# Optimization experiments

Measured on AMD Instinct MI355X. Metric: run time of the kernel, lower is better.

## Reference

```python
import math
import jax
import jax.numpy as jnp
from jax import lax

D_MODEL = 1024
BATCH = 8
SEQ = 2048
DEPTH = 4
DEC_BATCH = 32
DEC_SEQ = 4
PAST_LEN = 8192
PAGE_SIZE = 128

N_MIXERS = 3
N_SSD = (DEPTH + 2) // 3
N_SWA = (DEPTH + 1) // 3
N_DIFF = DEPTH // 3

D_FF = -((-8 * D_MODEL) // (3 * 256)) * 256

SSM_EXPAND = 2
D_INNER = SSM_EXPAND * D_MODEL
SSM_HEAD_DIM = 64
SSM_HEADS = D_INNER // SSM_HEAD_DIM
SSM_GROUPS = 4
D_STATE = 128
CONV_W = 4
CONV_DIM = D_INNER + 2 * SSM_GROUPS * D_STATE
SSM_IN_DIM = 2 * D_INNER + 2 * SSM_GROUPS * D_STATE + SSM_HEADS
SSD_CHUNK = 128

HEAD_DIM = 64
N_ATTN_HEADS = 12
NUM_BUCKETS = 32
MAX_DISTANCE = 2048

SWA_GROUPS = ((128, 1), (512, 4), (2048, 16))
SWA_HEADS_PER_GROUP = N_ATTN_HEADS // len(SWA_GROUPS)

DIFF_KV_HEADS = 4
DIFF_REP = N_ATTN_HEADS // DIFF_KV_HEADS
DIFF_V_DIM = 2 * HEAD_DIM
DIFF_QKV_DIM = N_ATTN_HEADS * 2 * HEAD_DIM + DIFF_KV_HEADS * 2 * HEAD_DIM + DIFF_KV_HEADS * DIFF_V_DIM
Q_BLOCK = 128

EPS = 1e-6


def rmsnorm(x, g):
    xf = x.astype(jnp.float32)
    y = xf * lax.rsqrt(jnp.mean(xf * xf, axis=-1, keepdims=True) + EPS)
    return (y * g.astype(jnp.float32)).astype(x.dtype)


def rel_bucket(dist):
    max_exact = NUM_BUCKETS // 2
    d = jnp.maximum(dist, 0)
    df = jnp.maximum(d, 1).astype(jnp.float32)
    large = max_exact + (jnp.log(df / max_exact) / math.log(MAX_DISTANCE / max_exact)
                         * (NUM_BUCKETS - max_exact)).astype(jnp.int32)
    return jnp.where(d < max_exact, d, jnp.minimum(large, NUM_BUCKETS - 1))


def swiglu(h, w_in, w_out):
    g, u = jnp.split(h @ w_in, 2, axis=-1)
    return (jax.nn.silu(g) * u) @ w_out


def segsum(a):
    t = a.shape[-1]
    cs = jnp.cumsum(a, axis=-1)
    diff = cs[..., :, None] - cs[..., None, :]
    return jnp.where(jnp.tril(jnp.ones((t, t), bool)), diff, -jnp.inf)


def ssd_scan(x, dt, a, b, c, h0):
    bt, L, H, P = x.shape
    G, N = b.shape[-2:]
    R = H // G
    q = SSD_CHUNK if L % SSD_CHUNK == 0 else L
    nc = L // q
    xdt = (x * dt[..., None]).reshape(bt, nc, q, G, R, P)
    adt = jnp.transpose((dt * a).reshape(bt, nc, q, G, R), (0, 1, 3, 4, 2))
    b = b.reshape(bt, nc, q, G, N)
    c = c.reshape(bt, nc, q, G, N)
    a_cum = jnp.cumsum(adt, axis=-1)
    cb = jnp.einsum('bcign,bcjgn->bcgij', c, b)
    w = cb[:, :, :, None] * jnp.exp(segsum(adt))
    y_diag = jnp.einsum('bcgrij,bcjgrp->bcigrp', w, xdt)
    decay_states = jnp.exp(a_cum[..., -1:] - a_cum)
    states = jnp.einsum('bcjgn,bcgrj,bcjgrp->bcgrpn', b, decay_states, xdt)
    states = jnp.concatenate([h0.reshape(bt, 1, G, R, P, N), states], axis=1)
    chunk_a = jnp.pad(jnp.transpose(a_cum[..., -1], (0, 2, 3, 1)), ((0, 0), (0, 0), (0, 0), (1, 0)))
    new_states = jnp.einsum('bgrzc,bcgrpn->bzgrpn', jnp.exp(segsum(chunk_a)), states)
    y_off = jnp.einsum('bcign,bcgrpn,bcgri->bcigrp', c, new_states[:, :-1], jnp.exp(a_cum))
    y = (y_diag + y_off).reshape(bt, L, H, P)
    return y, new_states[:, -1].reshape(bt, H, P, N)


def ssd_mixer(h, conv_state, ssm_state, w_in, conv_w, conv_b, dt_bias, a_log, d_skip, norm_g, w_out):
    f32 = jnp.float32
    bt, L, _ = h.shape
    z, xbc, dt = jnp.split(h @ w_in, [D_INNER, D_INNER + CONV_DIM], axis=-1)
    ext = jnp.concatenate([conv_state.astype(xbc.dtype), xbc], axis=1)
    conv = conv_b + sum(ext[:, k:k + L] * conv_w[k] for k in range(CONV_W))
    new_conv = ext[:, L:]
    xs, bs, cs = jnp.split(jax.nn.silu(conv), [D_INNER, D_INNER + SSM_GROUPS * D_STATE], axis=-1)
    xh = xs.reshape(bt, L, SSM_HEADS, SSM_HEAD_DIM).astype(f32)
    dtf = jax.nn.softplus(dt.astype(f32) + dt_bias.astype(f32))
    a = -jnp.exp(a_log.astype(f32))
    y, new_state = ssd_scan(xh, dtf, a,
                            bs.reshape(bt, L, SSM_GROUPS, D_STATE).astype(f32),
                            cs.reshape(bt, L, SSM_GROUPS, D_STATE).astype(f32),
                            ssm_state.astype(f32))
    y = y + xh * d_skip.astype(f32)[:, None]
    gated = (y.reshape(bt, L, D_INNER) * jax.nn.silu(z.astype(f32))).reshape(bt, L, SSM_GROUPS, D_INNER // SSM_GROUPS)
    y = rmsnorm(gated, norm_g.reshape(SSM_GROUPS, D_INNER // SSM_GROUPS)).reshape(bt, L, D_INNER)
    return y.astype(h.dtype) @ w_out, new_conv, new_state.astype(ssm_state.dtype)


def swa_project(h, w_qkv, q_norm, k_norm):
    bt, L, _ = h.shape
    q, k, v = jnp.split(h @ w_qkv, 3, axis=-1)
    shape = (bt, L, N_ATTN_HEADS, HEAD_DIM)
    return rmsnorm(q.reshape(shape), q_norm), rmsnorm(k.reshape(shape), k_norm), v.reshape(shape)


def _to_classes(t, dil, blk, lp):
    bt, L = t.shape[:2]
    rest = t.shape[2:]
    t = jnp.pad(t, [(0, 0), (0, lp - L)] + [(0, 0)] * len(rest))
    t = jnp.moveaxis(t.reshape((bt, lp // dil, dil) + rest), 2, 1)
    return t.reshape((bt, dil, lp // (dil * blk), blk) + rest)


def _from_classes(t, L):
    bt, dil, nb, blk = t.shape[:4]
    rest = t.shape[4:]
    t = jnp.moveaxis(t.reshape((bt, dil, nb * blk) + rest), 1, 2)
    return t.reshape((bt, nb * blk * dil) + rest)[:, :L]


def _with_prev(t):
    prev = jnp.concatenate([jnp.zeros_like(t[:, :, :1]), t[:, :, :-1]], axis=2)
    return jnp.concatenate([prev, t], axis=3)


def dilated_group_prompt(q, k, v, bias_tab, win, dil):
    f32 = jnp.float32
    L = q.shape[1]
    steps = win // dil
    blk = steps
    span = dil * blk
    lp = -(-L // span) * span
    nb = lp // span
    qb = _to_classes(q, dil, blk, lp)
    kk = _with_prev(_to_classes(k, dil, blk, lp))
    vv = _with_prev(_to_classes(v, dil, blk, lp))
    s = jnp.einsum('bcnihd,bcnjhd->bcnhij', qb, kk).astype(f32) * (HEAD_DIM ** -0.5)
    i = jnp.arange(blk)[:, None]
    j = jnp.arange(2 * blk)[None, :]
    step = blk + i - j
    bias = bias_tab[rel_bucket(jnp.clip(step, 0, steps) * dil)].astype(f32)
    s = s + jnp.transpose(bias, (2, 0, 1))
    key_sub = jnp.arange(nb)[:, None, None] * blk + j[None] - blk
    valid = (step >= 0)[None] & (step <= steps)[None] & (key_sub >= 0)
    s = jnp.where(valid[None, None, :, None], s, -jnp.inf)
    lse = jax.nn.logsumexp(s, axis=-1)
    p = jnp.exp(s - lse[..., None])
    o = jnp.einsum('bcnhij,bcnjhd->bcnihd', p, vv.astype(f32))
    return _from_classes(o, L), _from_classes(jnp.swapaxes(lse, -1, -2), L)


def dilated_group_sample(q, k, v, buf, bias_tab, win, dil):
    f32 = jnp.float32
    T = q.shape[1]
    lb = buf.shape[1]
    k_ext = jnp.concatenate([buf[:, :, 0], k.astype(buf.dtype)], axis=1)
    v_ext = jnp.concatenate([buf[:, :, 1], v.astype(buf.dtype)], axis=1)
    steps = win // dil
    n = jnp.arange(steps + 1)
    idx = lb + jnp.arange(T)[:, None] - n[None, :] * dil
    valid = idx >= 0
    idx = jnp.maximum(idx, 0)
    kg = k_ext[:, idx]
    vg = v_ext[:, idx]
    s = jnp.einsum('bthd,btnhd->bthn', q, kg).astype(f32) * (HEAD_DIM ** -0.5)
    s = s + bias_tab[rel_bucket(n * dil)].astype(f32).T
    s = jnp.where(valid[:, None, :], s, -jnp.inf)
    lse = jax.nn.logsumexp(s, axis=-1)
    p = jnp.exp(s - lse[..., None])
    o = jnp.einsum('bthn,btnhd->bthd', p, vg.astype(f32))
    keep = min(win, lb + T)
    new_buf = jnp.concatenate([buf, jnp.stack([k, v], axis=2).astype(buf.dtype)], axis=1)[:, lb + T - keep:]
    return o, lse, new_buf


def swa_combine(outs, lses, w_out):
    alpha = jax.nn.softmax(jnp.stack(lses, axis=0), axis=0)
    o = jnp.concatenate([alpha[g][..., None] * outs[g] for g in range(len(outs))], axis=2)
    bt, L = o.shape[:2]
    return o.reshape(bt, L, -1).astype(w_out.dtype) @ w_out


def swa_prompt(h, w_qkv, q_norm, k_norm, w_out, rel_bias):
    q, k, v = swa_project(h, w_qkv, q_norm, k_norm)
    L = h.shape[1]
    outs, lses, bufs = [], [], []
    for g, (win, dil) in enumerate(SWA_GROUPS):
        sl = slice(g * SWA_HEADS_PER_GROUP, (g + 1) * SWA_HEADS_PER_GROUP)
        o, lse = dilated_group_prompt(q[:, :, sl], k[:, :, sl], v[:, :, sl], rel_bias[:, sl], win, dil)
        outs.append(o)
        lses.append(lse)
        keep = min(win, L)
        bufs.append(jnp.stack([k[:, L - keep:, sl], v[:, L - keep:, sl]], axis=2))
    return swa_combine(outs, lses, w_out), bufs


def swa_sample(h, bufs, w_qkv, q_norm, k_norm, w_out, rel_bias):
    q, k, v = swa_project(h, w_qkv, q_norm, k_norm)
    outs, lses, new_bufs = [], [], []
    for g, (win, dil) in enumerate(SWA_GROUPS):
        sl = slice(g * SWA_HEADS_PER_GROUP, (g + 1) * SWA_HEADS_PER_GROUP)
        o, lse, nbuf = dilated_group_sample(q[:, :, sl], k[:, :, sl], v[:, :, sl], bufs[g], rel_bias[:, sl], win, dil)
        outs.append(o)
        lses.append(lse)
        new_bufs.append(nbuf)
    return swa_combine(outs, lses, w_out), new_bufs


def diff_project(h, w_qkv, q_norm, k_norm):
    bt, L, _ = h.shape
    q, k, v = jnp.split(h @ w_qkv, [N_ATTN_HEADS * 2 * HEAD_DIM, (N_ATTN_HEADS + DIFF_KV_HEADS) * 2 * HEAD_DIM], axis=-1)
    q = rmsnorm(q.reshape(bt, L, DIFF_KV_HEADS, DIFF_REP, 2, HEAD_DIM), q_norm)
    k = rmsnorm(k.reshape(bt, L, DIFF_KV_HEADS, 2, HEAD_DIM), k_norm)
    return q, k, v.reshape(bt, L, DIFF_KV_HEADS, DIFF_V_DIM)


def diff_lambda_value(lam_p, lam_init):
    lp = lam_p.astype(jnp.float32)
    return jnp.exp(jnp.sum(lp[0] * lp[1])) - jnp.exp(jnp.sum(lp[2] * lp[3])) + lam_init


def diff_attend(q, k, v, q_pos, k_pos, lam, rel_bias):
    f32 = jnp.float32
    tq, tk = q.shape[1], k.shape[1]
    s = jnp.einsum('bigrmd,bjgmd->bgrmij', q, k).astype(f32) * (HEAD_DIM ** -0.5)
    dist = q_pos[:, None] - k_pos[None, :]
    bias = rel_bias[rel_bucket(dist)].astype(f32).reshape(tq, tk, DIFF_KV_HEADS, DIFF_REP)
# ... rest of the reference not shown
```

## Files before the change

kernel.hip:

```cpp
#include <hip/hip_runtime.h>
#include <cstdio>
#include <cstdint>
#ifndef MK_PER_PHASE
#define MK_PER_PHASE 0
#endif
#ifndef REP_PRO
#define REP_PRO 1
#endif
#ifndef REP_SCAN
#define REP_SCAN 1
#endif
#ifndef REP_FFIN
#define REP_FFIN 1
#endif
#ifndef REP_SWA
#define REP_SWA 1
#endif
#ifndef REP_DATT
#define REP_DATT 1
#endif
#ifndef REP_DSMP
#define REP_DSMP 1
#endif
#ifndef REP_SCANP
// ... 798 lines not shown
        int tidS = tid; asm volatile("" : "+v"(tidS));
        const int lane = tidS & 63, wave = __builtin_amdgcn_readfirstlane(tidS >> 6), G = gridDim.x;
        LAS float* bc = (LAS float*)lds + wave * 1024;
        __syncthreads();
        for (int rep = 0; rep < REP_SCANS; ++rep)
        for (int task = wave * G + (int)blockIdx.x; task < NBS * 32; task += NWAVES * G) {
            const int b = task >> 5, h = task & 31, g = h >> 3, rb = MP + b * TS;
            f32x4 H[32];
            { const f32x4* sp = (const f32x4*)(sst + ((size_t)((b * 32 + h) * 64 + lane)) * 128);
#pragma unroll
              for (int q = 0; q < 32; ++q) H[q] = sp[q]; }
            float xv[4], zv[4], dtv[4];
            {
                int cch[5] = {h * 64 + lane, 2048 + g * 128 + lane, 2048 + g * 128 + 64 + lane, 2560 + g * 128 + lane, 2560 + g * 128 + 64 + lane};
#pragma unroll
                for (int ci = 0; ci < 5; ++ci) { const int cc = cch[ci];
                    float in[7];
#pragma unroll
                    for (int k = 0; k < 3; ++k) in[k] = cst[(size_t)(b * 3 + k) * CONVD + cc];
#pragma unroll
                    for (int k = 0; k < 4; ++k) in[3 + k] = bf2f(ZX[(size_t)(rb + k) * ZXW + 2048 + cc]);
                    const float w0 = convw[cc], w1 = convw[CONVD + cc], w2 = convw[2 * CONVD + cc], w3 = convw[3 * CONVD + cc], bs = convb[cc];
#pragma unroll
                    for (int tt = 0; tt < 4; ++tt) { const float v = silu_f(bs + w0 * in[tt] + w1 * in[tt + 1] + w2 * in[tt + 2] + w3 * in[tt + 3]);
                        if (ci == 0) xv[tt] = v; else bc[tt * 256 + (ci - 1) * 64 + lane] = v; }
                }
#pragma unroll
                for (int tt = 0; tt < 4; ++tt) { zv[tt] = bf2f(ZX[(size_t)(rb + tt) * ZXW + h * 64 + lane]); dtv[tt] = DT[(size_t)(rb + tt) * 32 + h]; }
            }
            LDS_WAIT(); __builtin_amdgcn_wave_barrier();
            const float a = -__expf(alog[h]), Dh = dsk[h];
#pragma unroll
            for (int tt = 0; tt < 4; ++tt) {
                const float dt = dtv[tt], dA = __expf(dt * a), dtx = dt * xv[tt];
                const LAS f32x4* Bp = (const LAS f32x4*)(bc + tt * 256); const LAS f32x4* Cp = Bp + 32;
                float y0 = 0.f, y1 = 0.f;
#pragma unroll
                for (int q = 0; q < 32; ++q) { const f32x4 bb = Bp[q], cq = Cp[q];
                    H[q] = H[q] * dA + bb * dtx;
                    y0 += cq[0] * H[q][0] + cq[1] * H[q][1]; y1 += cq[2] * H[q][2] + cq[3] * H[q][3]; }
                const float y = (y0 + y1) + Dh * xv[tt];
                YG[(size_t)(rb + tt) * DIN + h * 64 + lane] = (bf16)f2bf(y * silu_f(zv[tt]));
            }
            { f32x4* so = (f32x4*)(out + O_SSM_S + li * (NBS * 32 * 8192) + ((size_t)((b * 32 + h) * 64 + lane)) * 128);
#pragma unroll
              for (int q = 0; q < 32; ++q) so[q] = H[q]; }
            LDS_WAIT(); __builtin_amdgcn_wave_barrier();
        }
        __syncthreads();
    }
}

__device__ __forceinline__ int pi32_pos0(int tb8) { return ((tb8 >> 2) << 5) + 16 * (tb8 & 1) + 4 * ((tb8 >> 1) & 1); }
__device__ __forceinline__ void ssd_prepass_phase(const Args& A, int li) {
    int tid = threadIdx.x; asm volatile("" : "+v"(tid));
    const int lane = tid & 63, wave = __builtin_amdgcn_readfirstlane(tid >> 6);
    const int gw = blockIdx.x * NWAVES + wave, ngw = gridDim.x * NWAVES, gt = blockIdx.x * NTHR + tid, ngt = gridDim.x * NTHR;
    const bf16* ZX = (const bf16*)(A.ws + WS_ZX); const float* DT = (const float*)(A.ws + WS_DT);
    bf16* BC = (bf16*)(A.ws + WS_BC); bf16* BT = (bf16*)(A.ws + WS_BT); f32x4* SC = (f32x4*)(A.ws + WS_SC);
    const float* convw = (const float*)A.in[I_CONVW] + li * 4 * CONVD; const float* convb = (const float*)A.in[I_CONVB] + li * CONVD;
    const float* alog = (const float*)A.in[I_ALOG] + li * 32;
    for (int task = gt; task < NBP * 128 * 1024; task += ngt) {
        const int ch = task & 1023, tb = (task >> 10) & 127, b = task >> 17, cc = 2048 + ch, t0 = tb * 16;
        const float w0 = convw[cc], w1 = convw[CONVD + cc], w2 = convw[2 * CONVD + cc], w3 = convw[3 * CONVD + cc], bs = convb[cc];
        float v[19];
#pragma unroll
        for (int k = 0; k < 19; ++k) { const int t = t0 - 3 + k; v[k] = (t >= 0) ? bf2f(ZX[(size_t)(b * SEQ + t) * ZXW + 2048 + cc]) : 0.f; }
        float o[16];
#pragma unroll
        for (int e = 0; e < 16; ++e) { o[e] = silu_f(bs + w0 * v[e] + w1 * v[e + 1] + w2 * v[e + 2] + w3 * v[e + 3]); BC[(size_t)(b * SEQ + t0 + e) * 1024 + ch] = (bf16)f2bf(o[e]); }
        if (ch < 512) { const int g = ch >> 7, n = ch & 127; bf16* rowp = BT + (size_t)((b * 4 + g) * 128 + n) * SEQ + (t0 & ~63);
#pragma unroll
            for (int hb = 0; hb < 2; ++hb) { bf16* row = rowp + pi32_pos0((2 * tb + hb) & 7);
                v2u a; a.x = pk2(o[8 * hb + 0], o[8 * hb + 1]); a.y = pk2(o[8 * hb + 2], o[8 * hb + 3]); v2u c2; c2.x = pk2(o[8 * hb + 4], o[8 * hb + 5]); c2.y = pk2(o[8 * hb + 6], o[8 * hb + 7]);
                *(v2u*)row = a; *(v2u*)(row + 8) = c2; } }
    }
    for (int task = gw; task < NBP * 32 * 32; task += ngw) {
        const int h = task & 31, ck = (task >> 5) & 31, b = task >> 10, row = b * SEQ + ck * 64 + lane;
        const float dt = DT[(size_t)row * 32 + h], a = -__expf(alog[h]);
        float x = dt * a;
#pragma unroll
        for (int o = 1; o < 64; o <<= 1) { const float y = __shfl_up(x, o); if (lane >= o) x += y; }
        const float tot = __shfl(x, 63);
        SC[(size_t)row * 32 + h] = (f32x4){x, dt, dt * __expf(tot - x), __expf(x)};
    }
}


namespace ssdk { constexpr int PX = 144, PC = 272;
    constexpr int XST = 0, XSW = XST + 64 * PX, CM = XSW + 64 * PX, BM = CM + 64 * PC, BMT = BM + 64 * PC, HB = BMT + 128 * PX, SCL = HB + 64 * PC; }
template <int NJ>
__device__ __forceinline__ void ssd_stage1(LAS unsigned char* lds, const pg8::bf16x8 (&cf)[4], const LAS float* cumL, const LAS float* dtL, int r, int c, float Dh, pg8::bf16x8 (&wf)[2]) {
    constexpr int it = NJ - 1;
    f32x4 g4[4];
#pragma unroll
    for (int jt = 0; jt < 4; ++jt) g4[jt] = (f32x4){0.f, 0.f, 0.f, 0.f};
#pragma unroll
    for (int kh = 0; kh < 2; ++kh) {
        pg8::bf16x8 bfr[NJ][2];
#pragma unroll
        for (int jt = 0; jt < NJ; ++jt)
#pragma unroll
            for (int k2 = 0; k2 < 2; ++k2) bfr[jt][k2] = *(const LAS pg8::bf16x8*)(lds + ssdk::BM + (16 * jt + r) * ssdk::PC + (32 * (2 * kh + k2) + 8 * c) * 2);
        __builtin_amdgcn_sched_barrier(0);
#pragma unroll
        for (int k2 = 0; k2 < 2; ++k2)
#pragma unroll
            for (int jt = 0; jt < NJ; ++jt) g4[jt] = __builtin_amdgcn_mfma_f32_16x16x32_bf16(bfr[jt][k2], cf[2 * kh + k2], g4[jt], 0, 0, 0);
        __builtin_amdgcn_sched_barrier(0);
    }
    f32x4 cj[NJ], dj[NJ];
#pragma unroll
    for (int jt = 0; jt < NJ; ++jt) { cj[jt] = *(const LAS f32x4*)(cumL + 16 * jt + 4 * c); dj[jt] = *(const LAS f32x4*)(dtL + 16 * jt + 4 * c); }
    const float ci = cumL[16 * it + r];
#pragma unroll
    for (int jt = 0; jt < NJ; ++jt)
#pragma unroll
        for (int q = 0; q < 4; ++q) {
            float wv = g4[jt][q] * __expf(ci - cj[jt][q]) * dj[jt][q];
            if (jt == it) { const int jl = 4 * c + q; wv = (jl <= r) ? wv : 0.f; if (jl == r) wv += Dh; }
            g4[jt][q] = wv; }
#pragma unroll
    for (int kk = 0; kk < 2; ++kk) { v4u w; w.x = pk2(g4[2 * kk][0], g4[2 * kk][1]); w.y = pk2(g4[2 * kk][2], g4[2 * kk][3]); w.z = pk2(g4[2 * kk + 1][0], g4[2 * kk + 1][1]); w.w = pk2(g4[2 * kk + 1][2], g4[2 * kk + 1][3]);
        wf[kk] = __builtin_bit_cast(pg8::bf16x8, w); }
}

__device__ __forceinline__ void ssd_prompt_unit(const Args& A, LAS unsigned char* lds, int li, int b, int h) {
    const int tid = threadIdx.x, lane = tid & 63, wave = __builtin_amdgcn_readfirstlane(tid >> 6);
// ... 312 lines not shown
__device__ __forceinline__ float diff_lambda(const float* lp, int lane, float lam_init) {
    const float s1 = wave_sum(lp[lane] * lp[64 + lane]), s2 = wave_sum(lp[128 + lane] * lp[192 + lane]);
    return __expf(s1) - __expf(s2) + lam_init;
}

__device__ __forceinline__ void diff_attn_prompt_phase(const Args& A, LAS unsigned char* lds, float lam_init) {
    const int tid = threadIdx.x, lane = tid & 63, wave = __builtin_amdgcn_readfirstlane(tid >> 6);
    const int gw = blockIdx.x * NWAVES + wave, ngw = gridDim.x * NWAVES;
    LAS float* pw = (LAS float*)lds + wave * 128;
    const bf16* QD = (const bf16*)(A.ws + WS_QD); const bf16* KD = (const bf16*)(A.ws + WS_KD); const bf16* VD = (const bf16*)(A.ws + WS_VD); bf16* AOD = (bf16*)(A.ws + WS_AOD);
    const float* relb = (const float*)A.in[I_RELB]; const float* onorm = (const float*)A.in[I_DON];
    const float lam = diff_lambda((const float*)A.in[I_DLAM], lane, lam_init);
    const float on0 = onorm[2 * lane], on1 = onorm[2 * lane + 1];
    for (int it = gw; it < NBP * 12 * SEQ; it += ngw) {
        const int hb = it % 96, i = it / 96; const int b = hb / 12, h = hb - b * 12, g = h / 3;
        const int row = b * SEQ + i;
        v4u q0[8], q1[8];
#pragma unroll
        for (int k = 0; k < 8; ++k) { q0[k] = ((const v4u*)(QD + (size_t)row * DQW + (h * 2 + 0) * 64))[k]; q1[k] = ((const v4u*)(QD + (size_t)row * DQW + (h * 2 + 1) * 64))[k]; }
        float m0 = -INFINITY, m1 = -INFINITY, l0 = 0.f, l1 = 0.f, o00 = 0.f, o01 = 0.f, o10 = 0.f, o11 = 0.f;
#pragma unroll 1
        for (int jb = 0; jb <= (i >> 6); ++jb) {
            const int jj = jb * 64 + lane; float s0 = -INFINITY, s1 = -INFINITY;
            if (jj <= i) { const bf16* krow = KD + (size_t)(b * SEQ + jj) * DKW + g * 128; const float bias = relb[rel_bucket(i - jj) * 12 + h];
                s0 = dot64_bb(q0, krow) * 0.125f + bias; s1 = dot64_bb(q1, krow + 64) * 0.125f + bias; }
            const float mn0 = fmaxf(m0, wave_max(s0)), mn1 = fmaxf(m1, wave_max(s1));
            const float c0 = __expf(m0 - mn0), c1 = __expf(m1 - mn1);
            const float p0 = (jj <= i) ? __expf(s0 - mn0) : 0.f, p1 = (jj <= i) ? __expf(s1 - mn1) : 0.f;
            l0 = l0 * c0 + wave_sum(p0); l1 = l1 * c1 + wave_sum(p1);
            o00 *= c0; o01 *= c0; o10 *= c1; o11 *= c1; m0 = mn0; m1 = mn1;
            pw[lane] = p0; pw[64 + lane] = p1;
            LDS_WAIT(); __builtin_amdgcn_wave_barrier();
            const int nv = (i - jb * 64 + 1) < 64 ? (i - jb * 64 + 1) : 64;
#pragma unroll 4
            for (int k = 0; k < nv; ++k) { const float pp0 = pw[k], pp1 = pw[64 + k];
                const unsigned vv = *(const unsigned*)(VD + (size_t)(b * SEQ + jb * 64 + k) * DKW + g * 128 + 2 * lane);
                const float v0 = bflo(vv), v1 = bfhi(vv);
                o00 += pp0 * v0; o01 += pp0 * v1; o10 += pp1 * v0; o11 += pp1 * v1; }
            LDS_WAIT(); __builtin_amdgcn_wave_barrier();
        }
        const float i0 = 1.0f / l0, i1 = 1.0f / l1;
        const float a0 = o00 * i0 - lam * o10 * i1, a1 = o01 * i0 - lam * o11 * i1;
        const float ssq = wave_sum(a0 * a0 + a1 * a1), rr = rsqrtf(ssq * (1.0f / 128.0f) + EPS) * (1.0f - lam_init);
        *(unsigned*)(AOD + (size_t)row * DQW + h * 128 + 2 * lane) = pk2(a0 * rr * on0, a1 * rr * on1);
    }
}

__device__ __forceinline__ void diff_attn_prompt_mfma(const Args& A, LAS unsigned char* lds, float lam_init, int cidx, int ncu) {
    const int tid = threadIdx.x, lane = tid & 63, wave = __builtin_amdgcn_readfirstlane(tid >> 6);
    const int l31 = lane & 31, hh = lane >> 5, rg = wave >> 1, m = wave & 1;
    constexpr int KPITCH = 272, VPITCH = 144, KT_BYTES = 64 * KPITCH, VT_BYTES = 128 * VPITCH, BUF_BYTES = KT_BYTES + VT_BYTES;
    constexpr int VB_OFF = 2 * KT_BYTES;
    constexpr int L1_OFF = 2 * KT_BYTES + 3 * VT_BYTES;
    constexpr int CP_OFF = L1_OFF + 1024, CP_STRIDE = 2192;
    static_assert(CP_OFF + 4 * CP_STRIDE * 4 <= RING_BYTES, "diff attention LDS map");
    LAS float* cpy = (LAS float*)(lds + CP_OFF);
    LAS float* ex = (LAS float*)lds;
    LAS float* exl = (LAS float*)(lds + L1_OFF);
    const bf16* QD = (const bf16*)(A.ws + WS_QD); const bf16* KD = (const bf16*)(A.ws + WS_KD); const bf16* VTD = (const bf16*)(A.ws + WS_VTD); bf16* AOD = (bf16*)(A.ws + WS_AOD);
    const float* relb = (const float*)A.in[I_RELB]; const float* onorm = (const float*)A.in[I_DON];
    const float lam = diff_lambda((const float*)A.in[I_DLAM], lane, lam_init);
    const float LOG2E = 1.4426950408889634f, c1 = 0.125f * LOG2E;
    const int c = cidx, Gd = ncu;
    for (int ui = 0; ; ++ui) {
        const int rnd = ui, base = rnd * Gd; const int k = (rnd & 1) ? base + (Gd - 1 - c) : base + c;
        if (base >= 1536) break;
        __syncthreads();
        if (k < 1536) {
        const int qblk = 15 - k / 96, bh = k % 96, b = bh / 12, h = bh - b * 12, g = h / 3;
        for (int i = tid; i < 2176; i += NTHR) { const int d = 2048 - i; cpy[i] = (d >= 0 && d < 2048) ? relb[rel_bucket(d) * 12 + h] * 8.0f : 0.f; }
        __syncthreads();
        for (int n = tid; n < 3 * 2176; n += NTHR) { const int sc = 1 + n / 2176, i = n - (sc - 1) * 2176; cpy[sc * CP_STRIDE + i] = (i >= sc) ? cpy[i - sc] : 0.f; }
        const int q_abs = qblk * 128 + rg * 32 + l31, row = b * SEQ + q_abs;
        pg8::bf16x8 qf[4];
#pragma unroll
        for (int ks = 0; ks < 4; ++ks) qf[ks] = *(const pg8::bf16x8*)(QD + (size_t)row * DQW + (h * 2 + m) * 64 + 16 * ks + 8 * hh);
        f32x16 o[4];
#pragma unroll
        for (int i = 0; i < 4; ++i)
#pragma unroll
            for (int r = 0; r < 16; ++r) o[i][r] = 0.f;
        float m_run = -INFINITY, l_run = 0.f;
        const float THRU = 8.0f / c1;
        const LAS float* cb = cpy + (l31 & 3) * CP_STRIDE + ((l31 & 3) + 2048 - q_abs + 4 * hh);
        const int ntiles = 2 * qblk + 2, my_last = 2 * qblk + (rg >> 1);
        const int kkey = tid >> 4, kc = tid & 15, vdv = tid >> 3, vc = tid & 7;
        const char* ksrc = (const char*)(KD + (size_t)(b * SEQ) * DKW + g * 128);
        const char* vsrc = (const char*)(VTD + (size_t)((b * 4 + g) * 128) * SEQ);
        const unsigned koff = (unsigned)((kkey * DKW + kc * 8) * 2), voff = (unsigned)((vdv * SEQ + vc * 8) * 2);
        const int kdst = kkey * KPITCH + kc * 16, vdst = VB_OFF + vdv * VPITCH + vc * 16;
        v4u sa0, sa1, sa2, sa3;
#define DA_LOAD(R0, R1, R2, R3, t) do { const char* ks2 = ksrc + (size_t)(t) * 64 * DKW * 2; const char* vs2 = vsrc + (t) * 128; \
            R0 = *(const v4u*)(ks2 + koff); R1 = *(const v4u*)(ks2 + (size_t)32 * DKW * 2 + koff); R2 = *(const v4u*)(vs2 + voff); R3 = *(const v4u*)(vs2 + (size_t)64 * SEQ * 2 + voff); } while (0)
#define DA_STORE(R0, R1, R2, R3, t, vo) do { LAS unsigned char* nk = lds + ((t) & 1) * KT_BYTES + kdst; LAS unsigned char* nv = lds + (vo) + vdst; \
            *(LAS v4u*)(nk) = R0; *(LAS v4u*)(nk + 32 * KPITCH) = R1; *(LAS v4u*)(nv) = R2; *(LAS v4u*)(nv + 64 * VPITCH) = R3; } while (0)
#define DA_PV(vo) do { LAS unsigned char* Vb = lds + VB_OFF + (vo); \
_Pragma("unroll") \
            for (int kk = 0; kk < 4; ++kk) \
_Pragma("unroll") \
                for (int dvt = 0; dvt < 4; ++dvt) { const pg8::bf16x8 a = *(const LAS pg8::bf16x8*)(Vb + (dvt * 32 + l31) * VPITCH + kk * 32 + hh * 16); \
                    o[dvt] = __builtin_amdgcn_mfma_f32_32x32x16_bf16(a, pfp[kk], o[dvt], 0, 0, 0); } \
        } while (0)
#define DA_COMPUTE(kt) do { \
                LAS unsigned char* Kb = lds + (kt & 1) * KT_BYTES; \
                const bool offdiag = kt * 64 + 63 <= qblk * 128 + rg * 32; \
                f32x16 S[2]; \
                { const LAS float* cq = cb + kt * 64;        \
_Pragma("unroll") \
                    for (int sub = 0; sub < 2; ++sub) \
_Pragma("unroll") \
                        for (int j = 0; j < 4; ++j) { const f32x4 t4 = *(const LAS f32x4*)(cq + sub * 32 + 8 * j); \
                            S[sub][4 * j] = t4[0]; S[sub][4 * j + 1] = t4[1]; S[sub][4 * j + 2] = t4[2]; S[sub][4 * j + 3] = t4[3]; } \
                } \
_Pragma("unroll") \
                for (int ks = 0; ks < 4; ++ks) \
_Pragma("unroll") \
                    for (int sub = 0; sub < 2; ++sub) { const pg8::bf16x8 a = *(const LAS pg8::bf16x8*)(Kb + (sub * 32 + l31) * KPITCH + m * 128 + ks * 32 + hh * 16); \
                        S[sub] = __builtin_amdgcn_mfma_f32_32x32x16_bf16(a, qf[ks], S[sub], 0, 0, 0); } \
                if (!offdiag) { \
_Pragma("unroll") \
                    for (int sub = 0; sub < 2; ++sub) \
_Pragma("unroll") \
                        for (int r = 0; r < 16; ++r) { const int key = kt * 64 + sub * 32 + (r & 3) + 8 * (r >> 2) + 4 * hh; const int d = q_abs - key; \
                            S[sub][r] = d < 0 ? -INFINITY : S[sub][r]; } \
                } \
                  \
                float mx0 = -INFINITY, mx1 = -INFINITY; \
_Pragma("unroll") \
                for (int r = 0; r < 16; ++r) { mx0 = fmaxf(mx0, S[0][r]); mx1 = fmaxf(mx1, S[1][r]); } \
                float mx = fmaxf(mx0, mx1); \
                mx = fmaxf(mx, __shfl_xor(mx, 32)); \
                const float m_new = (mx > m_run + THRU) ? mx : m_run; \
                const bool moved = __builtin_amdgcn_ballot_w64(m_new != m_run) != 0ull; \
                const float alpha = __builtin_amdgcn_exp2f((m_run - m_new) * c1); \
                const float nmc = -m_new * c1; \
                DA_PV(vo_prev); \
                float rs0 = 0.f, rs1 = 0.f; \
_Pragma("unroll") \
                for (int r = 0; r < 16; ++r) { const float p0 = __builtin_amdgcn_exp2f(__builtin_fmaf(S[0][r], c1, nmc)); S[0][r] = p0; rs0 += p0; \
                    const float p1 = __builtin_amdgcn_exp2f(__builtin_fmaf(S[1][r], c1, nmc)); S[1][r] = p1; rs1 += p1; } \
                float rs = rs0 + rs1; \
                rs += __shfl_xor(rs, 32); \
                l_run = l_run * alpha + rs; m_run = m_new; \
_Pragma("unroll") \
                for (int kk = 0; kk < 4; ++kk) { const int sub = kk >> 1, r0 = (kk & 1) * 8; \
                    v4u w; w.x = pk2(S[sub][r0], S[sub][r0 + 1]); w.y = pk2(S[sub][r0 + 2], S[sub][r0 + 3]); w.z = pk2(S[sub][r0 + 4], S[sub][r0 + 5]); w.w = pk2(S[sub][r0 + 6], S[sub][r0 + 7]); \
                    pfp[kk] = __builtin_bit_cast(pg8::bf16x8, w); } \
                if (moved) { \
_Pragma("unroll") \
                    for (int i = 0; i < 4; ++i) \
_Pragma("unroll") \
                        for (int r = 0; r < 16; ++r) o[i][r] *= alpha; \
                } \
        } while (0)
        pg8::bf16x8 pfp[4];
#pragma unroll
        for (int kk = 0; kk < 4; ++kk) pfp[kk] = __builtin_bit_cast(pg8::bf16x8, v4u{0u, 0u, 0u, 0u});
        int vo_prev = 0, vo_cur = 0, vo_next = VT_BYTES, vo_free = 2 * VT_BYTES;
        DA_LOAD(sa0, sa1, sa2, sa3, 0); DA_STORE(sa0, sa1, sa2, sa3, 0, 0);
        __syncthreads();
#pragma unroll 1
        for (int kt = 0; kt < ntiles; ++kt) {
            if (kt + 1 < ntiles) DA_LOAD(sa0, sa1, sa2, sa3, kt + 1);
            DA_COMPUTE(kt);
            if (kt + 1 < ntiles) DA_STORE(sa0, sa1, sa2, sa3, kt + 1, vo_next);
            { const int t = (kt == 0) ? vo_free : vo_prev; vo_prev = vo_cur; vo_cur = vo_next; vo_next = t; }
            __syncthreads();
        }
        DA_PV(vo_prev);
        __syncthreads();
#undef DA_PV
#undef DA_COMPUTE
#undef DA_LOAD
#undef DA_STORE
        const float inv_l = 1.0f / l_run;
        if (m == 1) {
#pragma unroll
// ... 225 lines not shown
            float M = fmaxf(fmaxf(sn[0], sn[1]), fmaxf(sn[2], sn[3]));
            float mc[8];
#pragma unroll
            for (int c = 0; c < 8; ++c) { mc[c] = PART[((size_t)((b * 4 + g) * 8 + c) * 24 + qi) * PART_STRIDE + 128]; M = fmaxf(M, mc[c]); }
            float Lsum = 0.f, o0 = 0.f, o1 = 0.f;
#pragma unroll
            for (int c = 0; c < 8; ++c) { const float* pp = PART + ((size_t)((b * 4 + g) * 8 + c) * 24 + qi) * PART_STRIDE; const float w = __expf(mc[c] - M);
                Lsum += pp[129] * w; const f32x2 ov = *(const f32x2*)(pp + 2 * lane); o0 += ov[0] * w; o1 += ov[1] * w; }
#pragma unroll
            for (int t2 = 0; t2 < 4; ++t2) { if (t2 <= t) { const float w = __expf(sn[t2] - M); Lsum += w;
                const unsigned vv = *(const unsigned*)(VD + (size_t)(MP + b * 4 + t2) * DKW + g * 128 + 2 * lane); o0 += w * bflo(vv); o1 += w * bfhi(vv); } }
            const float inv = 1.0f / Lsum; res[m][0] = o0 * inv; res[m][1] = o1 * inv;
        }
        const float a0 = res[0][0] - lam * res[1][0], a1 = res[0][1] - lam * res[1][1];
        const float ssq = wave_sum(a0 * a0 + a1 * a1), rr = rsqrtf(ssq * (1.0f / 128.0f) + EPS) * (1.0f - lam_init);
        *(unsigned*)(AOD + (size_t)row * DQW + h * 128 + 2 * lane) = pk2(a0 * rr * on0, a1 * rr * on1);
    }
}

constexpr int N_PHASES = 27;
__global__ void __launch_bounds__(NTHR, 2) hybrid_fwd(Args args) {
    extern __shared__ __attribute__((aligned(16))) unsigned char lds_raw[];
    LAS unsigned char* lds = (LAS unsigned char*)lds_raw;
    const int tid = threadIdx.x;
    volatile LAS unsigned* MISC = (volatile LAS unsigned*)(lds + MISC_OFF);
    for (int u = tid; u < (LDS_BYTES - LDSCTL_OFF) / 4; u += NTHR) ((LAS unsigned*)(lds + LDSCTL_OFF))[u] = 0u;
    __syncthreads();
    unsigned char* ws = args.ws;
    XcdBarrier bar; bar.bar = (unsigned*)(ws + WS_CTL) + CW_BAR; bar.x = 0; bar.st = nullptr;
#if !MK_PER_PHASE
    bar = xcd_barrier_post((unsigned*)(ws + WS_CTL) + CW_BAR, MISC + 8);
#endif
    const int lo = args.ph_lo, hi = args.ph_hi, G = gridDim.x, bx = blockIdx.x;
#define IN(k) (lo <= (k) && (k) < hi)
#if MK_PER_PHASE
#define SEAM(k) do { } while (0)
#else
#define SEAM(k) do { if (IN((k) + 1)) xcd_barrier(bar); } while (0)
#endif
    float* SS = (float*)(ws + WS_SS);
    bf16* XB = (bf16*)(ws + WS_XB);
    const float lam_init2 = 0.47071301f;

#define GEMM_PHASE(EPI, E, Aptr, Bptr, Ncols, Kdim) do { pg8::Gemm g_{(const pg8::bf16_t*)(Aptr), (const pg8::bf16_t*)(Bptr), MP, (Ncols), (Kdim)}; pg8::StaticOrder S_; S_.init(MP, (Ncols), G, bx); \
        pg8::gemm_phase<EPI, pg8::StaticOrder, true, true>(lds, g_, S_, E); } while (0)

    int ph = 0;
    if (IN(0)) { for (int rep = 0; rep < REP_PRO; ++rep) { prologue_phase(args, lds); __syncthreads(); } SEAM(0); for (int rep = 0; rep < PROBE_BAR; ++rep) xcd_barrier(bar); }

#define SSD_LAYER(P, LI, SSIN, SSMID, FFL, SSOUT, FIN) \
    if (IN((P) + 0)) { EpiSsdIn E{(bf16*)(ws + WS_ZX), (float*)(ws + WS_DT), SS + (SSIN) * (MPAD * 16), (const float*)args.in[I_DTB] + (LI) * 32}; \
        if (PROBE_SSDIN) GEMM_PHASE(EpiSsdIn, E, XB, ws + WS_WSSDIN + (LI) * al4k(SZ_WSSDIN), ZXW, DM); GEMM_PHASE(EpiSsdIn, E, XB, ws + WS_WSSDIN + (LI) * al4k(SZ_WSSDIN), ZXW, DM); \
        sk_ssdin(args, (const bf16*)(ws + WS_WSSDIN + (LI) * al4k(SZ_WSSDIN)), SS + (SSIN) * (MPAD * 16), (const float*)args.in[I_DTB] + (LI) * 32, (64 * 20) % G); SEAM((P) + 0); } \
    if (IN((P) + 1)) { for (int rep = 0; rep < REP_PRE; ++rep) ssd_prepass_phase(args, (LI)); SEAM((P) + 1); } \
    if (IN((P) + 2)) { for (int rep = 0; rep < REP_SCAN; ++rep) { ssd_scan_phase(args, lds, (LI)); __syncthreads(); } SEAM((P) + 2); } \
    if (IN((P) + 3)) { ssd_gatenorm_phase(args, (LI), (bf16*)(ws + WS_YG)); if (PROBE_GN) ssd_gatenorm_phase(args, (LI), (bf16*)(ws + WS_ACT)); SEAM((P) + 3); } \
    if (IN((P) + 4)) { EpiRes E{XB, SS + (SSMID) * (MPAD * 16), nullptr, XB}; GEMM_PHASE(EpiRes, E, ws + WS_YG, ws + WS_WSSDOUT + (LI) * al4k(SZ_WSSDOUT), DM, DIN); \
        sk_res(args, (const bf16*)(ws + WS_YG), DIN, (const bf16*)(ws + WS_WSSDOUT + (LI) * al4k(SZ_WSSDOUT)), SS + (SSMID) * (MPAD * 16), nullptr, 0); SEAM((P) + 4); } \
    FFN_LAYER((P) + 5, FFL, SSMID, SSOUT, FIN)
#define FFN_LAYER(P, FFL, SSMID, SSOUT, FIN) \
    if (IN((P) + 0)) { EpiSwiGlu E{(bf16*)(ws + WS_ACT), SS + (SSMID) * (MPAD * 16)}; if (PROBE_FFIN == 1) { GEMM_PHASE(EpiSwiGlu, E, XB, ws + WS_WFFIN + (FFL) * al4k(SZ_WFFIN), 2 * DFF, DM); } if (PROBE_FFIN == 2) { EpiNone EN; GEMM_PHASE(EpiNone, EN, XB, ws + WS_WFFIN + (FFL) * al4k(SZ_WFFIN), 2 * DFF, DM); } GEMM_PHASE(EpiSwiGlu, E, XB, ws + WS_WFFIN + (FFL) * al4k(SZ_WFFIN), 2 * DFF, DM); \
        for (int rep = 0; rep < REP_SKSW; ++rep) sk_swiglu(args, (const bf16*)(ws + WS_WFFIN + (FFL) * al4k(SZ_WFFIN)), SS + (SSMID) * (MPAD * 16), (64 * 22) % G); for (int rep = 0; rep < REP_COPY; ++rep) cache_copy_slice(args, (FFL), 6, (64 * 22) % G); SEAM((P) + 0); } \
    if (IN((P) + 1)) { EpiRes E{XB, SS + ((SSOUT) & 7) * (MPAD * 16), (FIN) ? args.out : nullptr, XB}; if (PROBE_FFOUT) { EpiRes E2{XB, (float*)(ws + WS_ZX + ((size_t)96 << 20)), nullptr, (bf16*)(ws + WS_YG)}; GEMM_PHASE(EpiRes, E2, ws + WS_ACT, ws + WS_WFFOUT + (FFL) * al4k(SZ_WFFOUT), DM, DFF); } GEMM_PHASE(EpiRes, E, ws + WS_ACT, ws + WS_WFFOUT + (FFL) * al4k(SZ_WFFOUT), DM, DFF); \
        sk_res(args, (const bf16*)(ws + WS_ACT), DFF, (const bf16*)(ws + WS_WFFOUT + (FFL) * al4k(SZ_WFFOUT)), SS + ((SSOUT) & 7) * (MPAD * 16), (FIN) ? args.out : nullptr, 0); SEAM((P) + 1); }

    SSD_LAYER(1, 0, 0, 1, 0, 2, false)

    if (IN(8)) { EpiSwaQkv E{(bf16*)(ws + WS_QS), (bf16*)(ws + WS_KS), (bf16*)(ws + WS_VS), (bf16*)(ws + WS_VTS), SS + 2 * (MPAD * 16), (const float*)args.in[I_SWAQN], (const float*)args.in[I_SWAKN], args.out};
        if (PROBE_QKV) GEMM_PHASE(EpiSwaQkv, E, XB, ws + WS_WSWAQKV, 2304, DM); GEMM_PHASE(EpiSwaQkv, E, XB, ws + WS_WSWAQKV, 2304, DM); sk_swaqkv(args, (const bf16*)(ws + WS_WSWAQKV), SS + 2 * (MPAD * 16), (64 * 9) % G); cache_copy_slice(args, 4, 6, (64 * 9) % G); SEAM(8); }
    if (IN(9)) { for (int rep = 0; rep < REP_SWA; ++rep) { swa_attn_phase(args, lds); __syncthreads(); } SEAM(9); }
    if (IN(10)) { swa_combine_phase(args); SEAM(10); }
    if (IN(11)) { EpiRes E{XB, SS + 3 * (MPAD * 16), nullptr, XB}; GEMM_PHASE(EpiRes, E, ws + WS_AO, ws + WS_WSWAOUT, DM, SWAW); sk_res(args, (const bf16*)(ws + WS_AO), SWAW, (const bf16*)(ws + WS_WSWAOUT), SS + 3 * (MPAD * 16), nullptr, 0); SEAM(11); }
    FFN_LAYER(12, 1, 3, 4, false)

    if (IN(14)) { EpiDiffQkv E{(bf16*)(ws + WS_QD), (bf16*)(ws + WS_KD), (bf16*)(ws + WS_VD), (bf16*)(ws + WS_VTD), SS + 4 * (MPAD * 16), (const float*)args.in[I_DQN], (const float*)args.in[I_DKN], args.out};
        if (PROBE_QKV) GEMM_PHASE(EpiDiffQkv, E, XB, ws + WS_WDQKV, 2560, DM); GEMM_PHASE(EpiDiffQkv, E, XB, ws + WS_WDQKV, 2560, DM); sk_diffqkv(args, (const bf16*)(ws + WS_WDQKV), SS + 4 * (MPAD * 16), (64 * 10) % G); cache_copy_slice(args, 5, 6, (64 * 10) % G); SEAM(14); }
    if (IN(15)) {
        if (DIFF_PARTITION && G % 32 == 0) { const int grp = bx >> 3, xl = bx & 7;
            if ((grp & 3) == 0) diff_sample_partial_mfma(args, lds, (grp >> 2) * 8 + xl, G / 4);
            else diff_attn_prompt_mfma(args, lds, lam_init2, ((grp >> 2) * 3 + (grp & 3) - 1) * 8 + xl, G - G / 4); }
        else { diff_attn_prompt_mfma(args, lds, lam_init2, bx, G); if (REP_DATT > 1) diff_attn_prompt_mfma(args, lds, lam_init2, bx, G); diff_sample_partial_mfma(args, lds, bx, G); if (REP_DSMP > 1) diff_sample_partial_mfma(args, lds, bx, G); }
        SEAM(15); }
    if (IN(16)) { diff_sample_combine_phase(args, lam_init2); SEAM(16); }
    if (IN(17)) { EpiRes E{XB, SS + 5 * (MPAD * 16), nullptr, XB}; GEMM_PHASE(EpiRes, E, ws + WS_AOD, ws + WS_WDOUT, DM, DQW); sk_res(args, (const bf16*)(ws + WS_AOD), DQW, (const bf16*)(ws + WS_WDOUT), SS + 5 * (MPAD * 16), nullptr, 0); SEAM(17); }
    FFN_LAYER(18, 2, 5, 6, false)

    SSD_LAYER(20, 1, 6, 7, 3, 8, true)
    (void)ph;
#undef IN
#undef SEAM
}

extern "C" void kernel_launch(void* const* d_in, const int* in_sizes, int n_in, void* d_out, int out_size, void* d_ws, size_t ws_size, hipStream_t stream) {
    static int grid = 0;
    if (grid == 0) {
        if (n_in != N_IN || out_size != O_TOTAL || ws_size < WS_END) { fprintf(stderr, "kernel_launch: unexpected shapes: n_in %d out %d ws %zu (need %zu)\n", n_in, out_size, ws_size, (size_t)WS_END); grid = -1; return; }
        int dev = 0, cus = 0, per_cu = 0;
        if (hipGetDevice(&dev) != hipSuccess || hipDeviceGetAttribute(&cus, hipDeviceAttributeMultiprocessorCount, dev) != hipSuccess) { grid = -1; return; }
        if (hipFuncSetAttribute((const void*)hybrid_fwd, hipFuncAttributeMaxDynamicSharedMemorySize, LDS_BYTES) != hipSuccess) { fprintf(stderr, "kernel_launch: hipFuncSetAttribute failed\n"); grid = -1; return; }
        if (hipOccupancyMaxActiveBlocksPerMultiprocessor(&per_cu, (const void*)hybrid_fwd, NTHR, LDS_BYTES) != hipSuccess || per_cu < 1) fprintf(stderr, "kernel_launch: occupancy query says %d\n", per_cu);
        (void)hipGetLastError();
        grid = cus;
    }
    if (grid < 0) return;
    if (hipMemsetAsync((char*)d_ws + WS_CTL, 0, WS_ZERO_BYTES, stream) != hipSuccess) { fprintf(stderr, "kernel_launch: memset failed\n"); return; }
    Args a{};
    for (int i = 0; i < N_IN; ++i) a.in[i] = d_in[i];
// ... 10 lines not shown
```

Before: 3.297 ms.

## Restructure SSD conv prepass per block with LDS-staged transpose; skip bias load on diagonal tiles

The SSD prepass now has one block handle a 64-timestep by 512-channel tile. Each thread convolves 64 steps and packs bf16 pairs. The transposed B layout is staged through LDS so the global writes become coalesced 16-byte rows instead of scattered 8-byte pieces. In differential attention prompt, the relative-bias prefill is loaded only for off-diagonal tiles; diagonal tiles start from zero and add the bias from the LDS table during masking. The CP stride is also changed. The prepass keeps many registers live (67 raw values plus 32 packed outputs), which may hurt occupancy, and it adds block barriers.

Measured after the change: 3.289 ms, median of 2. About the same (-0.2%).

```diff
diff --git a/kernel.hip b/kernel.hip
--- a/kernel.hip
+++ b/kernel.hip
@@ -874,7 +874,7 @@
 }
 
 __device__ __forceinline__ int pi32_pos0(int tb8) { return ((tb8 >> 2) << 5) + 16 * (tb8 & 1) + 4 * ((tb8 >> 1) & 1); }
-__device__ __forceinline__ void ssd_prepass_phase(const Args& A, int li) {
+__device__ __forceinline__ void ssd_prepass_phase(const Args& A, LAS unsigned char* lds, int li) {
     int tid = threadIdx.x; asm volatile("" : "+v"(tid));
     const int lane = tid & 63, wave = __builtin_amdgcn_readfirstlane(tid >> 6);
     const int gw = blockIdx.x * NWAVES + wave, ngw = gridDim.x * NWAVES, gt = blockIdx.x * NTHR + tid, ngt = gridDim.x * NTHR;
@@ -882,20 +882,33 @@
     bf16* BC = (bf16*)(A.ws + WS_BC); bf16* BT = (bf16*)(A.ws + WS_BT); f32x4* SC = (f32x4*)(A.ws + WS_SC);
     const float* convw = (const float*)A.in[I_CONVW] + li * 4 * CONVD; const float* convb = (const float*)A.in[I_CONVB] + li * CONVD;
     const float* alog = (const float*)A.in[I_ALOG] + li * 32;
-    for (int task = gt; task < NBP * 128 * 1024; task += ngt) {
-        const int ch = task & 1023, tb = (task >> 10) & 127, b = task >> 17, cc = 2048 + ch, t0 = tb * 16;
+    for (int wt = blockIdx.x; wt < NBP * 32 * 2; wt += gridDim.x) {
+        const int hc = wt & 1, tb4 = (wt >> 1) & 31, b = wt >> 6, ch = hc * 512 + tid, cc = 2048 + ch, t0 = tb4 * 64;
         const float w0 = convw[cc], w1 = convw[CONVD + cc], w2 = convw[2 * CONVD + cc], w3 = convw[3 * CONVD + cc], bs = convb[cc];
-        float v[19];
-#pragma unroll
-        for (int k = 0; k < 19; ++k) { const int t = t0 - 3 + k; v[k] = (t >= 0) ? bf2f(ZX[(size_t)(b * SEQ + t) * ZXW + 2048 + cc]) : 0.f; }
-        float o[16];
-#pragma unroll
-        for (int e = 0; e < 16; ++e) { o[e] = silu_f(bs + w0 * v[e] + w1 * v[e + 1] + w2 * v[e + 2] + w3 * v[e + 3]); BC[(size_t)(b * SEQ + t0 + e) * 1024 + ch] = (bf16)f2bf(o[e]); }
-        if (ch < 512) { const int g = ch >> 7, n = ch & 127; bf16* rowp = BT + (size_t)((b * 4 + g) * 128 + n) * SEQ + (t0 & ~63);
-#pragma unroll
-            for (int hb = 0; hb < 2; ++hb) { bf16* row = rowp + pi32_pos0((2 * tb + hb) & 7);
-                v2u a; a.x = pk2(o[8 * hb + 0], o[8 * hb + 1]); a.y = pk2(o[8 * hb + 2], o[8 * hb + 3]); v2u c2; c2.x = pk2(o[8 * hb + 4], o[8 * hb + 5]); c2.y = pk2(o[8 * hb + 6], o[8 * hb + 7]);
-                *(v2u*)row = a; *(v2u*)(row + 8) = c2; } }
+        unsigned raw[67];
+#pragma unroll
+        for (int k = 0; k < 67; ++k) { const int t = t0 - 3 + k; raw[k] = 0u; if (t >= 0) raw[k] = (unsigned)ZX[(size_t)(b * SEQ + t) * ZXW + 2048 + cc]; }
+        unsigned op[32];
+#pragma unroll
+        for (int e = 0; e < 64; e += 2) {
+            const float oa = silu_f(bs + w0 * bflo(raw[e]) + w1 * bflo(raw[e + 1]) + w2 * bflo(raw[e + 2]) + w3 * bflo(raw[e + 3]));
+            const float ob = silu_f(bs + w0 * bflo(raw[e + 1]) + w1 * bflo(raw[e + 2]) + w2 * bflo(raw[e + 3]) + w3 * bflo(raw[e + 4]));
+            BC[(size_t)(b * SEQ + t0 + e) * 1024 + ch] = (bf16)f2bf(oa); BC[(size_t)(b * SEQ + t0 + e + 1) * 1024 + ch] = (bf16)f2bf(ob);
+            op[e >> 1] = pk2(oa, ob);
+        }
+        if (hc == 0) {
+            LAS unsigned char* rowl = lds + tid * 144;
+#pragma unroll
+            for (int tb8 = 0; tb8 < 8; ++tb8) { const int p0 = ((tb8 >> 2) << 5) + 16 * (tb8 & 1) + 4 * ((tb8 >> 1) & 1);
+                v2u a; a.x = op[4 * tb8]; a.y = op[4 * tb8 + 1]; v2u c2; c2.x = op[4 * tb8 + 2]; c2.y = op[4 * tb8 + 3];
+                *(LAS v2u*)(rowl + p0 * 2) = a; *(LAS v2u*)(rowl + (p0 + 8) * 2) = c2; }
+            __syncthreads();
+#pragma unroll
+            for (int j = 0; j < 8; ++j) { const int id = j * NTHR + tid, rw = id >> 3, c = id & 7;
+                const v4u piece = *(const LAS v4u*)(lds + rw * 144 + c * 16);
+                *(v4u*)(BT + (size_t)((b * 4 + (rw >> 7)) * 128 + (rw & 127)) * SEQ + t0 + c * 8) = piece; }
+            __syncthreads();
+        }
     }
     for (int task = gw; task < NBP * 32 * 32; task += ngw) {
         const int h = task & 31, ck = (task >> 5) & 31, b = task >> 10, row = b * SEQ + ck * 64 + lane;
@@ -1314,7 +1327,7 @@
     constexpr int KPITCH = 272, VPITCH = 144, KT_BYTES = 64 * KPITCH, VT_BYTES = 128 * VPITCH, BUF_BYTES = KT_BYTES + VT_BYTES;
     constexpr int VB_OFF = 2 * KT_BYTES;
     constexpr int L1_OFF = 2 * KT_BYTES + 3 * VT_BYTES;
-    constexpr int CP_OFF = L1_OFF + 1024, CP_STRIDE = 2192;
+    constexpr int CP_OFF = L1_OFF + 1024, CP_STRIDE = 2208;
     static_assert(CP_OFF + 4 * CP_STRIDE * 4 <= RING_BYTES, "diff attention LDS map");
     LAS float* cpy = (LAS float*)(lds + CP_OFF);
     LAS float* ex = (LAS float*)lds;
@@ -1367,12 +1380,18 @@
                 LAS unsigned char* Kb = lds + (kt & 1) * KT_BYTES; \
                 const bool offdiag = kt * 64 + 63 <= qblk * 128 + rg * 32; \
                 f32x16 S[2]; \
-                { const LAS float* cq = cb + kt * 64;        \
+                if (offdiag) { \
+                    const LAS float* cq = cb + kt * 64; \
 _Pragma("unroll") \
                     for (int sub = 0; sub < 2; ++sub) \
 _Pragma("unroll") \
                         for (int j = 0; j < 4; ++j) { const f32x4 t4 = *(const LAS f32x4*)(cq + sub * 32 + 8 * j); \
                             S[sub][4 * j] = t4[0]; S[sub][4 * j + 1] = t4[1]; S[sub][4 * j + 2] = t4[2]; S[sub][4 * j + 3] = t4[3]; } \
+                } else { \
+_Pragma("unroll") \
+                    for (int sub = 0; sub < 2; ++sub) \
+_Pragma("unroll") \
+                        for (int r = 0; r < 16; ++r) S[sub][r] = 0.f; \
                 } \
 _Pragma("unroll") \
                 for (int ks = 0; ks < 4; ++ks) \
@@ -1384,7 +1403,7 @@
                     for (int sub = 0; sub < 2; ++sub) \
 _Pragma("unroll") \
                         for (int r = 0; r < 16; ++r) { const int key = kt * 64 + sub * 32 + (r & 3) + 8 * (r >> 2) + 4 * hh; const int d = q_abs - key; \
-                            S[sub][r] = d < 0 ? -INFINITY : S[sub][r]; } \
+                            const float x = S[sub][r] + cpy[2048 - (d < 0 ? 0 : d)]; S[sub][r] = d < 0 ? -INFINITY : x; } \
                 } \
                   \
                 float mx0 = -INFINITY, mx1 = -INFINITY; \
@@ -1716,7 +1735,7 @@
     if (IN((P) + 0)) { EpiSsdIn E{(bf16*)(ws + WS_ZX), (float*)(ws + WS_DT), SS + (SSIN) * (MPAD * 16), (const float*)args.in[I_DTB] + (LI) * 32}; \
         if (PROBE_SSDIN) GEMM_PHASE(EpiSsdIn, E, XB, ws + WS_WSSDIN + (LI) * al4k(SZ_WSSDIN), ZXW, DM); GEMM_PHASE(EpiSsdIn, E, XB, ws + WS_WSSDIN + (LI) * al4k(SZ_WSSDIN), ZXW, DM); \
         sk_ssdin(args, (const bf16*)(ws + WS_WSSDIN + (LI) * al4k(SZ_WSSDIN)), SS + (SSIN) * (MPAD * 16), (const float*)args.in[I_DTB] + (LI) * 32, (64 * 20) % G); SEAM((P) + 0); } \
-    if (IN((P) + 1)) { for (int rep = 0; rep < REP_PRE; ++rep) ssd_prepass_phase(args, (LI)); SEAM((P) + 1); } \
+    if (IN((P) + 1)) { for (int rep = 0; rep < REP_PRE; ++rep) ssd_prepass_phase(args, lds, (LI)); SEAM((P) + 1); } \
     if (IN((P) + 2)) { for (int rep = 0; rep < REP_SCAN; ++rep) { ssd_scan_phase(args, lds, (LI)); __syncthreads(); } SEAM((P) + 2); } \
     if (IN((P) + 3)) { ssd_gatenorm_phase(args, (LI), (bf16*)(ws + WS_YG)); if (PROBE_GN) ssd_gatenorm_phase(args, (LI), (bf16*)(ws + WS_ACT)); SEAM((P) + 3); } \
     if (IN((P) + 4)) { EpiRes E{XB, SS + (SSMID) * (MPAD * 16), nullptr, XB}; GEMM_PHASE(EpiRes, E, ws + WS_YG, ws + WS_WSSDOUT + (LI) * al4k(SZ_WSSDOUT), DM, DIN); \
```
